# Performance work log

Hardware: AMD Instinct MI355X
Metric: run time of the kernel (lower is better)

## Reference

```python
import jax
import jax.numpy as jnp
from jax import lax

D_MODEL = 1024
BATCH = 4
SEQ = 8192
DEPTH = 4

CHUNK = 64
N_MIXERS = 4
Q_BLOCK = 128
NORM_EPS = 1e-6
D_FF = 4 * D_MODEL

SB_HEADS = 16
SB_HEAD_DIM = D_MODEL // SB_HEADS
HG_HEADS = 8
HG_KEY_DIM = D_MODEL // HG_HEADS
HG_VAL_DIM = D_MODEL // HG_HEADS
RW_HEAD_DIM = 64
RW_HEADS = D_MODEL // RW_HEAD_DIM
RW_DECAY_LORA = 64
RW_AAA_LORA = 64
RW_GATE_LORA = 128
RW_GN_EPS = 64e-5
RW_DECAY_OFFSET = 0.5
SC_WIDTH = 3

N_SB = (DEPTH + N_MIXERS - 1) // N_MIXERS
N_HG = (DEPTH + N_MIXERS - 2) // N_MIXERS
N_RW = (DEPTH + N_MIXERS - 3) // N_MIXERS
N_SC = (DEPTH + N_MIXERS - 4) // N_MIXERS


def rms_norm(x, g):
    xf = x.astype(jnp.float32)
    y = xf * lax.rsqrt(jnp.mean(jnp.square(xf), axis=-1, keepdims=True) + NORM_EPS)
    return (y * g.astype(jnp.float32)).astype(x.dtype)


def squared_relu_mlp(x, w_up, w_down):
    return jnp.square(jax.nn.relu(x @ w_up)) @ w_down


def stick_breaking_mixer(xn, w_qkv, w_out):
    B, S, _ = xn.shape
    qkv = xn @ w_qkv
    q, k, v = jnp.split(qkv, 3, axis=-1)
    heads = lambda t: t.reshape(B, S, SB_HEADS, SB_HEAD_DIM).transpose(0, 2, 1, 3)
    q, k, v = heads(q), heads(k), heads(v)
    scale = SB_HEAD_DIM ** -0.5
    outs = []
    for blk in range(S // Q_BLOCK):
        start = blk * Q_BLOCK
        end = start + Q_BLOCK
        kb, vb = k[:, :, :end], v[:, :, :end]
        z = jnp.einsum('bhqd,bhkd->bhqk', q[:, :, start:end], kb).astype(jnp.float32) * scale
        mask = jnp.arange(end)[None, :] < (start + jnp.arange(Q_BLOCK))[:, None]
        log_rest = jnp.where(mask, jax.nn.log_sigmoid(-z), 0.0)
        suffix = lax.cumsum(log_rest, axis=3, reverse=True) - log_rest
        attn = jnp.where(mask, jnp.exp(jax.nn.log_sigmoid(z) + suffix), 0.0)
        outs.append(jnp.einsum('bhqk,bhkd->bhqd', attn.astype(vb.dtype), vb))
    o = jnp.concatenate(outs, axis=2).transpose(0, 2, 1, 3).reshape(B, S, D_MODEL)
    return o @ w_out


def hgrn_lower_bound(table, layer_idx):
    p = jax.nn.softmax(table.astype(jnp.float32), axis=0)
    c = jnp.cumsum(p, axis=0)
    return c[layer_idx] - c[0]


def hgrn2_mixer(xn, w_in, lb, norm_g, w_out):
    B, S, _ = xn.shape
    nc = S // CHUNK
    proj = (xn @ w_in).astype(jnp.float32)
    q, fz, iv, g = jnp.split(proj, 4, axis=-1)
    q = jax.nn.silu(q)
    log_f = jnp.logaddexp(jnp.log(lb), jnp.log1p(-lb) + jax.nn.log_sigmoid(fz))
    kf = -jnp.expm1(log_f)

    def chunks(t, dim):
        return t.reshape(B, nc, CHUNK, HG_HEADS, dim).transpose(1, 0, 3, 2, 4)

    causal = jnp.tril(jnp.ones((CHUNK, CHUNK), dtype=bool))

    def step(state, inp):
        qc, lfc, kc, vc = inp
        b = lax.cumsum(lfc, axis=2)
        inter = jnp.einsum('bhtk,bhkv->bhtv', qc * jnp.exp(b), state)
        diff = b[:, :, :, None, :] - b[:, :, None, :, :]
        decay = jnp.exp(jnp.where(causal[None, None, :, :, None], diff, -jnp.inf))
        scores = jnp.einsum('bhtk,bhtsk,bhsk->bhts', qc, decay, kc)
        intra = jnp.einsum('bhts,bhsv->bhtv', scores, vc)
        b_last = b[:, :, -1:, :]
        new_state = (jnp.exp(b_last[:, :, 0, :])[..., None] * state
                     + jnp.einsum('bhsk,bhsv->bhkv', kc * jnp.exp(b_last - b), vc))
        return new_state, inter + intra

    s0 = jnp.zeros((B, HG_HEADS, HG_KEY_DIM, HG_VAL_DIM), jnp.float32)
    _, o = lax.scan(step, s0, (chunks(q, HG_KEY_DIM), chunks(log_f, HG_KEY_DIM),
                               chunks(kf, HG_KEY_DIM), chunks(iv, HG_VAL_DIM)))
    o = o.transpose(1, 0, 3, 2, 4).reshape(B, S, HG_HEADS, HG_VAL_DIM)
    o = o * lax.rsqrt(jnp.mean(jnp.square(o), axis=-1, keepdims=True) + NORM_EPS)
    o = o.reshape(B, S, D_MODEL) * norm_g * jax.nn.silu(g)
    return (o @ w_out).astype(xn.dtype)


def rwkv7_mixer(xn, mix, w_in, w0, w1, w2, a0, a1, a2, g1, g2, k_k, k_a, r_k, ln_g, ln_b, w_out):
    B, S, _ = xn.shape
    xf = xn.astype(jnp.float32)
    xx = jnp.pad(xf, ((0, 0), (1, 0), (0, 0)))[:, :S] - xf
    lerp = lambda c: xf + xx * mix[c]
    r = lerp(0) @ w_in[0]
    k = lerp(1) @ w_in[1]
    v = lerp(2) @ w_in[2]
    w_log = -jax.nn.softplus(-(w0 + jnp.tanh(lerp(3) @ w1) @ w2)) - RW_DECAY_OFFSET
    decay = jnp.exp(-jnp.exp(w_log))
    a = jax.nn.sigmoid(a0 + (lerp(4) @ a1) @ a2)
    g = jax.nn.sigmoid(lerp(5) @ g1) @ g2
    heads = lambda t: t.reshape(B, S, RW_HEADS, RW_HEAD_DIM)
    kk = heads(k * k_k)
    kk = kk / jnp.maximum(jnp.linalg.norm(kk, axis=-1, keepdims=True), 1e-12)
    k = k * (1.0 + (a - 1.0) * k_a)
    r_h, k_h, v_h, w_h, a_h = heads(r), heads(k), heads(v), heads(decay), heads(a)
    tm = lambda t: jnp.swapaxes(t, 0, 1)

    def step(state, inp):
        r_t, w_t, k_t, v_t, kk_t, a_t = inp
        sa = jnp.einsum('bhvk,bhk->bhv', state, -kk_t)
        state = (state * w_t[:, :, None, :]
                 + sa[..., None] * (kk_t * a_t)[:, :, None, :]
                 + v_t[..., None] * k_t[:, :, None, :])
        return state, jnp.einsum('bhvk,bhk->bhv', state, r_t)

    s0 = jnp.zeros((B, RW_HEADS, RW_HEAD_DIM, RW_HEAD_DIM), jnp.float32)
    _, y = lax.scan(step, s0, (tm(r_h), tm(w_h), tm(k_h), tm(v_h), tm(kk), tm(a_h)))
    y = jnp.swapaxes(y, 0, 1)
    mu = jnp.mean(y, axis=-1, keepdims=True)
    var = jnp.mean(jnp.square(y - mu), axis=-1, keepdims=True)
    yn = ((y - mu) * lax.rsqrt(var + RW_GN_EPS)).reshape(B, S, D_MODEL) * ln_g + ln_b
    bonus = jnp.sum(r_h * k_h * r_k, axis=-1, keepdims=True) * v_h
    out = (yn + bonus.reshape(B, S, D_MODEL)) * g
    return (out @ w_out).astype(xn.dtype)


def short_conv_mixer(xn, w_in, conv_w, conv_b, w_out):
    bg, cg, hx = jnp.split(xn @ w_in, 3, axis=-1)
    u = cg * hx
    y = lax.conv_general_dilated(u, conv_w[:, None, :].astype(u.dtype), window_strides=(1,),
                                 padding=[(SC_WIDTH - 1, 0)],
                                 dimension_numbers=('NWC', 'WIO', 'NWC'),
                                 feature_group_count=D_MODEL) + conv_b
    return (bg * y) @ w_out


def setup_inputs(seed: int = 0) -> dict:
    key = jax.random.key(seed)
    ks = list(jax.random.split(key, 40))
    nrm = lambda shape, scale: scale * jax.random.normal(ks.pop(), shape, jnp.float32)
    D = D_MODEL
    inv = D ** -0.5
    return {
        'x': nrm((BATCH, SEQ, D), 1.0),
        'norm_mix_g': 1.0 + nrm((DEPTH, D), 0.02),
        'norm_ffn_g': 1.0 + nrm((DEPTH, D), 0.02),
        'ffn_w_up': nrm((DEPTH, D, D_FF), inv),
        'ffn_w_down': nrm((DEPTH, D_FF, D), D_FF ** -0.5),
        'final_norm_g': 1.0 + nrm((D,), 0.02),
        'sb_w_qkv': nrm((N_SB, D, 3 * D), inv),
        'sb_w_out': nrm((N_SB, D, D), inv),
        'hg_w_in': nrm((N_HG, D, 4 * D), inv),
        'hg_lower_bounds': nrm((DEPTH, D), 0.1),
        'hg_norm_g': 1.0 + nrm((N_HG, D), 0.02),
        'hg_w_out': nrm((N_HG, D, D), inv),
        'rw_mix': jax.random.uniform(ks.pop(), (N_RW, 6, D), jnp.float32),
        'rw_w_in': nrm((N_RW, 3, D, D), inv),
        'rw_w0': nrm((N_RW, D), 0.5),
        'rw_w1': nrm((N_RW, D, RW_DECAY_LORA), inv),
        'rw_w2': nrm((N_RW, RW_DECAY_LORA, D), 0.5 * RW_DECAY_LORA ** -0.5),
        'rw_a0': nrm((N_RW, D), 0.1),
        'rw_a1': nrm((N_RW, D, RW_AAA_LORA), inv),
        'rw_a2': nrm((N_RW, RW_AAA_LORA, D), 0.5 * RW_AAA_LORA ** -0.5),
        'rw_g1': nrm((N_RW, D, RW_GATE_LORA), inv),
        'rw_g2': nrm((N_RW, RW_GATE_LORA, D), RW_GATE_LORA ** -0.5),
        'rw_k_k': 0.85 + nrm((N_RW, D), 0.02),
        'rw_k_a': 1.0 + nrm((N_RW, D), 0.02),
        'rw_r_k': nrm((N_RW, RW_HEADS, RW_HEAD_DIM), 0.1),
        'rw_ln_g': 1.0 + nrm((N_RW, D), 0.02),
        'rw_ln_b': nrm((N_RW, D), 0.02),
        'rw_w_out': nrm((N_RW, D, D), inv),
        'sc_w_in': nrm((N_SC, D, 3 * D), inv),
        'sc_conv_w': nrm((N_SC, SC_WIDTH, D), SC_WIDTH ** -0.5),
        'sc_conv_b': nrm((N_SC, D), 0.02),
        'sc_w_out': nrm((N_SC, D, D), inv),
    }


def reference(x, norm_mix_g, norm_ffn_g, ffn_w_up, ffn_w_down, final_norm_g,
              sb_w_qkv, sb_w_out, hg_w_in, hg_lower_bounds, hg_norm_g, hg_w_out,
              rw_mix, rw_w_in, rw_w0, rw_w1, rw_w2, rw_a0, rw_a1, rw_a2, rw_g1, rw_g2,
              rw_k_k, rw_k_a, rw_r_k, rw_ln_g, rw_ln_b, rw_w_out,
              sc_w_in, sc_conv_w, sc_conv_b, sc_w_out):
    h = x
    for i in range(DEPTH):
        m, j = i % N_MIXERS, i // N_MIXERS
        xn = rms_norm(h, norm_mix_g[i])
        if m == 0:
            y = stick_breaking_mixer(xn, sb_w_qkv[j], sb_w_out[j])
        elif m == 1:
            lb = hgrn_lower_bound(hg_lower_bounds, i)
            y = hgrn2_mixer(xn, hg_w_in[j], lb, hg_norm_g[j], hg_w_out[j])
        elif m == 2:
            y = rwkv7_mixer(xn, rw_mix[j], rw_w_in[j], rw_w0[j], rw_w1[j], rw_w2[j],
                            rw_a0[j], rw_a1[j], rw_a2[j], rw_g1[j], rw_g2[j],
                            rw_k_k[j], rw_k_a[j], rw_r_k[j], rw_ln_g[j], rw_ln_b[j], rw_w_out[j])
        else:
            y = short_conv_mixer(xn, sc_w_in[j], sc_conv_w[j], sc_conv_b[j], sc_w_out[j])
        h = h + y
        h = h + squared_relu_mlp(rms_norm(h, norm_ffn_g[i]), ffn_w_up[i], ffn_w_down[i])
    return rms_norm(h, final_norm_g)
```

## Files before the change

kernel.hip:

```cpp
#include <hip/hip_runtime.h>
#include <hip/hip_cooperative_groups.h>
#include <cstdio>
#include <cstdint>
namespace cg = cooperative_groups;
namespace pg8 {
#define PG8_LAS __attribute__((address_space(3)))
typedef unsigned short bf16_t;
typedef short bf16x8 __attribute__((ext_vector_type(8)));
typedef float f32x4 __attribute__((ext_vector_type(4)));
typedef unsigned u32x4 __attribute__((ext_vector_type(4)));
constexpr int BM = 256, BK = 64, HALF = 128, HTB = HALF * BK * 2  , STAGE_BYTES = 8 * HTB, NXCD = 8, WGM = 8;

__host__ __device__ __forceinline__ int lds_byte(int r, int c) { const int st = (r >> 4) * 2 + (c >> 5), rr = r & 15, cc = c & 31, ob = rr * 64 + cc * 2; return st * 1024 + (ob ^ (((ob >> 9) & 1) << 5)); }
__host__ __device__ __forceinline__ void stage_rc(int b, int& R, int& C) { const int st = b / 1024, sb = b % 1024, swz = sb ^ (((sb >> 9) & 1) << 5); R = (st >> 1) * 16 + swz / 64; C = (st & 1) * 32 + (swz % 64) / 2; }
__host__ __device__ __forceinline__ int perm32(int rho) { const int n = rho >> 4, i = rho & 15; return 8 * (i >> 2) + 4 * n + (i & 3); }

struct Unit { int pm, pn; };
struct Gemm { const bf16_t* A; const bf16_t* Bt; int M, N, K; };

struct StaticOrder {
    int nM, nN, nwg, G, c;
    __host__ __device__ void init(int M, int N, int G_, int c_) { nM = M / BM; nN = N / BM; nwg = nM * nN; G = G_; c = c_; }
    __host__ __device__ bool next(int i, Unit& u) const {
        const long L = (long)i * G + c; if (L >= nwg) return false;
// ... 94 lines not shown
                    f32x4 v[2] = {acc[ai][bj][m][0], acc[ai][bj][m][1]};
                    if (lora) {
#pragma unroll
                        for (int n = 0; n < 2; ++n)
#pragma unroll
                            for (int j = 0; j < 4; ++j) {
                                float x = v[n][j];
                                if (bj == 1) x = fast_sigmoid(x);
                                else if (wc < 2) x = 1.0f - 2.0f * __builtin_amdgcn_rcpf(1.0f + __builtin_amdgcn_exp2f(fminf(x, 40.f) * (2.0f * LOG2E)));
                                v[n][j] = x;
                            }
                    }
                    u32x4 w; w.x = cvt_pk_bf16(v[0][0], v[0][1]); w.y = cvt_pk_bf16(v[0][2], v[0][3]); w.z = cvt_pk_bf16(v[1][0], v[1][1]); w.w = cvt_pk_bf16(v[1][2], v[1][3]);
                    *(u32x4*)(rowp + bj * HALF) = w;
                }
            }
    }
};
struct EpiRw2 {
    static constexpr bool PERM = true, AFTER_DRAIN = false;
    bf16_t* WM; size_t offA, offG; const float* w0; const float* a0;
    __device__ __forceinline__ void operator()(const f32x4 (&acc)[2][2][4][2], const Unit& u, int wr, int wc, int fr, int fq) const {
        const int row0 = u.pm * BM + wr * 64 + fr; const int t = u.pn >> 2;
        bf16_t* base = WM + (t == 1 ? offA : (size_t)0) + (t == 2 ? offG : (size_t)0);
        const float* bias = t == 0 ? w0 : a0;
        const int col0 = (u.pn & 3) * BM + wc * 32 + 8 * fq;
        f32x4 bv[2][2];
#pragma unroll
        for (int bj = 0; bj < 2; ++bj)
#pragma unroll
            for (int n = 0; n < 2; ++n) bv[bj][n] = (t < 2) ? *(const f32x4*)(bias + col0 + bj * HALF + 4 * n) : (f32x4){0.f, 0.f, 0.f, 0.f};
#pragma unroll
        for (int ai = 0; ai < 2; ++ai)
#pragma unroll
            for (int m = 0; m < 4; ++m) {
                bf16_t* rowp = base + (size_t)(row0 + ai * HALF + m * 16) * 1024 + col0;
#pragma unroll
                for (int bj = 0; bj < 2; ++bj) {
                    f32x4 v[2] = {acc[ai][bj][m][0], acc[ai][bj][m][1]};
                    if (t < 2) {
                        v[0] += bv[bj][0]; v[1] += bv[bj][1];
#pragma unroll
                        for (int n = 0; n < 2; ++n)
#pragma unroll
                            for (int j = 0; j < 4; ++j) {
                                float x = fast_sigmoid(v[n][j]);
                                if (t == 0) x = 1.0f - __builtin_amdgcn_exp2f(x * (-0.6065306597126334f * LOG2E));
                                v[n][j] = x;
                            }
                    }
                    u32x4 w; w.x = cvt_pk_bf16(v[0][0], v[0][1]); w.y = cvt_pk_bf16(v[0][2], v[0][3]); w.z = cvt_pk_bf16(v[1][0], v[1][1]); w.w = cvt_pk_bf16(v[1][2], v[1][3]);
                    *(u32x4*)(rowp + bj * HALF) = w;
                    asm volatile("" ::: "memory");
                }
            }
    }
};
struct EpiResid {
    static constexpr bool PERM = false, AFTER_DRAIN = false;
    const float* base; float* out; bf16_t* hb; float* rsq;
    __device__ __forceinline__ void operator()(const f32x4 (&acc)[2][2][4][2], const Unit& u, int wr, int wc, int fr, int fq) const {
        const int col0 = u.pn * BM + wc * 32 + 4 * fq;
#pragma unroll
        for (int ai = 0; ai < 2; ++ai) {
            f32x4 pre[4][2][2];
#pragma unroll
            for (int m = 0; m < 4; ++m) { const size_t off = (size_t)(u.pm * BM + ai * HALF + wr * 64 + m * 16 + fr) * 1024 + col0;
#pragma unroll
                for (int bj = 0; bj < 2; ++bj)
#pragma unroll
                    for (int n = 0; n < 2; ++n) pre[m][bj][n] = *(const f32x4*)(base + off + bj * HALF + n * 16); }
#pragma unroll
            for (int m = 0; m < 4; ++m) {
                const int row = u.pm * BM + ai * HALF + wr * 64 + m * 16 + fr; const size_t off = (size_t)row * 1024 + col0;
                float ss = 0.f;
#pragma unroll
                for (int bj = 0; bj < 2; ++bj)
#pragma unroll
                    for (int n = 0; n < 2; ++n) {
                        const f32x4 o = pre[m][bj][n] + acc[ai][bj][m][n];
                        *(f32x4*)(out + off + bj * HALF + n * 16) = o;
                        u32x2 w; w.x = cvt_pk_bf16(o[0], o[1]); w.y = cvt_pk_bf16(o[2], o[3]);
                        if (hb) *(u32x2*)(hb + off + bj * HALF + n * 16) = w;
                        ss += (o[0] * o[0] + o[1] * o[1]) + (o[2] * o[2] + o[3] * o[3]);
                    }
                ss += __shfl_xor(ss, 16); ss += __shfl_xor(ss, 32);
                if (fq == 0) rsq[(size_t)row * 16 + u.pn * 4 + wc] = ss;
            }
        }
    }
};
template <class Epi, class Sched, bool ALIGN_EPI = false, bool SP2 = false>
__device__ __forceinline__ void gemm_phase(PG8_LAS unsigned char* lds, const Gemm g, const Sched& S, const Epi& E) {
    int tid_ = threadIdx.x; asm volatile("" : "+v"(tid_)); const int tid = tid_, wid = __builtin_amdgcn_readfirstlane(tid >> 6), lane = tid & 63, wr = wid >> 2, wc = wid & 3, fr = lane & 15, fq = lane >> 4;
    const int K = g.K, nt = K / BK;
    unsigned voffA[2], voffB[2];
#pragma unroll
    for (int i = 0; i < 2; ++i) { int R, C; stage_rc(tid * 16 + i * 8192, R, C); const int Rb = Epi::PERM ? ((R & ~31) + perm32(R & 31)) : R;
        voffA[i] = (unsigned)(R * K + C) * 2u; voffB[i] = (unsigned)(Rb * K + C) * 2u; }
    const size_t kstep = (size_t)(BK * 2);
    const size_t hstep = (size_t)HALF * K * 2;
    const size_t tstep = 2 * hstep;
    const unsigned ldsw = (unsigned)wid * 1024u;
    const int aoff = lds_byte(wr * 64 + fr, fq * 8), boff = lds_byte(wc * 32 + fr, fq * 8);
#define PG8_SA(b, h) (((b) * 2 + (h)) * HTB)
#define PG8_SB(b, h) ((4 + (b) * 2 + (h)) * HTB)
#define PG8_STAGE(bufoff, gbase, voff) do { _Pragma("unroll") for (int _i = 0; _i < 2; ++_i) \
        __builtin_amdgcn_global_load_lds((const unsigned*)((const char*)(gbase) + (voff)[_i]), (PG8_LAS unsigned*)(lds + (bufoff) + ldsw + _i * 8192), 16, 0, 0); } while (0)
#define PG8_LDA(dst, b, h) do { _Pragma("unroll") for (int m = 0; m < 4; ++m) _Pragma("unroll") for (int k = 0; k < 2; ++k) dst[m][k] = *(const PG8_LAS bf16x8*)(lds + PG8_SA(b, h) + aoff + m * 2048 + k * 1024); } while (0)
#define PG8_LDB(dst, b, h) do { _Pragma("unroll") for (int n = 0; n < 2; ++n) _Pragma("unroll") for (int k = 0; k < 2; ++k) dst[n][k] = *(const PG8_LAS bf16x8*)(lds + PG8_SB(b, h) + boff + n * 2048 + k * 1024); } while (0)
#define PG8_MMA(ai, bj, At, Bt) do { __builtin_amdgcn_s_setprio(1); _Pragma("unroll") for (int m = 0; m < 4; ++m) _Pragma("unroll") for (int n = 0; n < 2; ++n) _Pragma("unroll") for (int k = 0; k < 2; ++k) \
        acc[ai][bj][m][n] = __builtin_amdgcn_mfma_f32_16x16x32_bf16(Bt[n][k], At[m][k], acc[ai][bj][m][n], 0, 0, 0); __builtin_amdgcn_s_setprio(0); } while (0)
#define PG8_WAIT_V(n) asm volatile("s_waitcnt vmcnt(" #n ")" ::: "memory")
#define PG8_WAIT_L(n) asm volatile("s_waitcnt lgkmcnt(" #n ")" ::: "memory")
#define PG8_BAR __builtin_amdgcn_s_barrier()
#define PG8_SCHED __builtin_amdgcn_sched_barrier(0)
    Unit cur, nxt; int ui = 0;
    if (!S.next(0, cur)) return;
    f32x4 acc[2][2][4][2];
#pragma unroll
    for (int a = 0; a < 2; ++a)
#pragma unroll
        for (int b = 0; b < 2; ++b)
#pragma unroll
            for (int m = 0; m < 4; ++m)
#pragma unroll
                for (int n = 0; n < 2; ++n) acc[a][b][m][n] = (f32x4){0.f, 0.f, 0.f, 0.f};
    bf16x8 At[4][2], B0[2][2], B1[2][2];
    const char* cA = (const char*)g.A + (size_t)cur.pm * tstep; const char* cB = (const char*)g.Bt + (size_t)cur.pn * tstep;
    S.a_ready(cur);
    if constexpr (SP2) {
        PG8_STAGE(PG8_SB(0, 0), cB, voffB); PG8_STAGE(PG8_SB(0, 1), cB + hstep, voffB); PG8_STAGE(PG8_SA(0, 0), cA, voffA); PG8_STAGE(PG8_SA(0, 1), cA + hstep, voffA);
        if (wr == 1) PG8_BAR;
        PG8_WAIT_V(2); PG8_BAR;
        PG8_STAGE(PG8_SB(1, 0), cB + kstep, voffB); PG8_STAGE(PG8_SA(1, 0), cA + kstep, voffA); PG8_STAGE(PG8_SB(1, 1), cB + hstep + kstep, voffB);
        PG8_WAIT_V(6); PG8_BAR;
    } else {
        PG8_STAGE(PG8_SB(0, 0), cB, voffB); PG8_STAGE(PG8_SA(0, 0), cA, voffA); PG8_STAGE(PG8_SB(0, 1), cB + hstep, voffB); PG8_STAGE(PG8_SA(0, 1), cA + hstep, voffA);
        if (wr == 1) PG8_BAR;
        PG8_WAIT_V(4); PG8_BAR;
        PG8_STAGE(PG8_SB(1, 0), cB + kstep, voffB); PG8_STAGE(PG8_SA(1, 0), cA + kstep, voffA); PG8_STAGE(PG8_SB(1, 1), cB + hstep + kstep, voffB);
        PG8_WAIT_V(6); PG8_BAR;
    }
    for (;;) {
        const bool has_next = S.next(ui + 1, nxt);
        const char* nA = has_next ? (const char*)g.A + (size_t)nxt.pm * tstep : cA; const char* nB = has_next ? (const char*)g.Bt + (size_t)nxt.pn * tstep : cB;
        for (int t = 0; t < nt; t += 2) {
            const bool last = (t == nt - 2);
            const char* a1 = cA + (size_t)(t + 1) * kstep;
            const char* a2 = last ? nA : cA + (size_t)(t + 2) * kstep; const char* b2 = last ? nB : cB + (size_t)(t + 2) * kstep;
            const char* a3 = a2 + kstep; const char* b3 = b2 + kstep;
            if (last && has_next) S.a_ready(nxt);
            if constexpr (SP2) {
            PG8_LDB(B0, 0, 0); PG8_LDB(B1, 0, 1); PG8_SCHED; PG8_LDA(At, 0, 0); PG8_STAGE(PG8_SA(1, 1), a1 + hstep, voffA);
            PG8_WAIT_V(8); PG8_WAIT_L(0); PG8_BAR; PG8_MMA(0, 0, At, B0); PG8_MMA(0, 1, At, B1); PG8_BAR; PG8_SCHED;
            PG8_LDA(At, 0, 1); PG8_STAGE(PG8_SB(0, 0), b2, voffB); PG8_STAGE(PG8_SB(0, 1), b2 + hstep, voffB); PG8_STAGE(PG8_SA(0, 0), a2, voffA);
            PG8_WAIT_V(8); PG8_WAIT_L(0); PG8_BAR; PG8_MMA(1, 0, At, B0); PG8_MMA(1, 1, At, B1); PG8_BAR; PG8_SCHED;
            PG8_LDB(B0, 1, 0); PG8_LDB(B1, 1, 1); PG8_SCHED; PG8_LDA(At, 1, 0); PG8_STAGE(PG8_SA(0, 1), a2 + hstep, voffA);
            PG8_WAIT_V(8); PG8_WAIT_L(0); PG8_BAR; PG8_MMA(0, 0, At, B0); PG8_MMA(0, 1, At, B1); PG8_BAR; PG8_SCHED;
            PG8_LDA(At, 1, 1); PG8_STAGE(PG8_SB(1, 0), b3, voffB); PG8_STAGE(PG8_SB(1, 1), b3 + hstep, voffB); PG8_STAGE(PG8_SA(1, 0), a3, voffA);
            PG8_WAIT_V(8); PG8_WAIT_L(0); PG8_BAR; PG8_MMA(1, 0, At, B0); PG8_MMA(1, 1, At, B1); PG8_BAR; PG8_SCHED;
            } else {
            PG8_LDB(B0, 0, 0); PG8_SCHED; PG8_LDA(At, 0, 0); PG8_STAGE(PG8_SA(1, 1), a1 + hstep, voffA);
            PG8_WAIT_L(8); PG8_BAR; PG8_WAIT_L(0); PG8_MMA(0, 0, At, B0); PG8_BAR; PG8_SCHED;
            PG8_LDB(B1, 0, 1); PG8_STAGE(PG8_SB(0, 0), b2, voffB);
            PG8_BAR; PG8_WAIT_L(0); PG8_MMA(0, 1, At, B1); PG8_BAR;
// ... 267 lines not shown
        }
#undef HGL_LOAD
#pragma unroll
        for (int kt = 0; kt < 8; ++kt) {
#pragma unroll
            for (int i = 0; i < 4; ++i) SL[((size_t)(bh * 8 + seg) * 128 + 16 * kt + 4 * fq + i) * 128 + 16 * w + fr] = S[kt][i];
            if (w == 0 && fr == 0) *(f32x4*)(DT + (size_t)(bh * 8 + seg) * 128 + 16 * kt + 4 * fq) = DTt[kt];
        }
    }
}
__device__ __forceinline__ void hg_out(const bf16* QT, const bf16* KTL, const bf16* KT, const bf16* IV, const float* DB, const float* SL, const float* DT, const float* norm_g, bf16* SGO, LAS unsigned char* lds) {
    int tid_ = threadIdx.x; asm volatile("" : "+v"(tid_)); const int tid = tid_, lane = tid & 63, w = __builtin_amdgcn_readfirstlane(tid >> 6), fr = lane & 15, fq = lane >> 4;
    LAS float* ssb = (LAS float*)lds;
    for (int unit = blockIdx.x; unit < 256; unit += gridDim.x) {
        const int seg = unit & 7, bh = unit >> 3, h = bh & 7, b = bh >> 3;
        f32x4 S[8];
#pragma unroll
        for (int kt = 0; kt < 8; ++kt) S[kt] = (f32x4){0.f, 0.f, 0.f, 0.f};
        for (int j = 0; j < seg; ++j) {
#pragma unroll
            for (int kt = 0; kt < 8; ++kt) {
                const f32x4 dt = *(const f32x4*)(DT + (size_t)(bh * 8 + j) * 128 + 16 * kt + 4 * fq);
#pragma unroll
                for (int i = 0; i < 4; ++i) S[kt][i] = S[kt][i] * dt[i] + SL[((size_t)(bh * 8 + j) * 128 + 16 * kt + 4 * fq + i) * 128 + 16 * w + fr];
            }
        }
        const float ng = norm_g[128 * h + 16 * w + fr];
        const size_t m0 = (size_t)b * SEQ + (size_t)seg * 1024;
        v2u qn[8], kn[8];
        { const bf16* qp = QT + (m0 + fr) * 1024 + 128 * h + 4 * fq; const bf16* kp = KTL + (m0 + fr) * 1024 + 128 * h + 4 * fq;
#pragma unroll
          for (int x = 0; x < 8; ++x) { qn[x] = *(const v2u*)(qp + 16 * x); kn[x] = *(const v2u*)(kp + 16 * x); } }
        unsigned short vn[4], gn[4];
        { const bf16* vp = IV + (m0 + 4 * fq) * 1024 + 128 * h + 16 * w + fr; const bf16* gq = SGO + (m0 + 4 * fq) * 1024 + 128 * h + 16 * w + fr;
          vn[0] = vp[0]; vn[1] = vp[1024]; vn[2] = vp[2048]; vn[3] = vp[3072]; gn[0] = gq[0]; gn[1] = gq[1024]; gn[2] = gq[2048]; gn[3] = gq[3072]; }
        for (int ci = 0; ci < 64; ++ci) {
            const size_t chunk = (m0 >> 4) + ci, mrow = m0 + 16 * ci;
            v2u ktv[8]; f32x4 dv[8];
#pragma unroll
            for (int kt = 0; kt < 8; ++kt) { ktv[kt] = *(const v2u*)(KT + (chunk * 1024 + 128 * h + 16 * kt + fr) * 16 + 4 * fq); dv[kt] = *(const f32x4*)(DB + chunk * 1024 + 128 * h + 16 * kt + 4 * fq); }
            const unsigned v0 = vn[0], v1 = vn[1], v2 = vn[2], v3 = vn[3];
            bf16* gp = SGO + (mrow + 4 * fq) * 1024 + 128 * h + 16 * w + fr;
            const float sg0 = bf1(gn[0]), sg1 = bf1(gn[1]), sg2 = bf1(gn[2]), sg3 = bf1(gn[3]);
            { const size_t mn = m0 + 16 * (ci + 1 < 64 ? ci + 1 : ci); const bf16* vp = IV + (mn + 4 * fq) * 1024 + 128 * h + 16 * w + fr; const bf16* gq = SGO + (mn + 4 * fq) * 1024 + 128 * h + 16 * w + fr;
              if (ci + 1 < 64) { vn[0] = vp[0]; vn[1] = vp[1024]; vn[2] = vp[2048]; vn[3] = vp[3072]; gn[0] = gq[0]; gn[1] = gq[1024]; gn[2] = gq[2048]; gn[3] = gq[3072]; } }
            v2u qc[8], kc[8];
#pragma unroll
            for (int x = 0; x < 8; ++x) { qc[x] = qn[x]; kc[x] = kn[x]; }
            { const size_t mn = m0 + 16 * (ci + 1 < 64 ? ci + 1 : ci); const bf16* qp = QT + (mn + fr) * 1024 + 128 * h + 4 * fq; const bf16* kp = KTL + (mn + fr) * 1024 + 128 * h + 4 * fq;
#pragma unroll
              for (int x = 0; x < 8; ++x) { qn[x] = *(const v2u*)(qp + 16 * x); kn[x] = *(const v2u*)(kp + 16 * x); } }
            const bf16x8 vb = mk8(v0 | (v1 << 16), v2 | (v3 << 16), 0u, 0u);
            f32x4 pt = (f32x4){0.f, 0.f, 0.f, 0.f};
#pragma unroll
            for (int p = 0; p < 4; ++p) pt = __builtin_amdgcn_mfma_f32_16x16x32_bf16(mk8(kc[2 * p].x, kc[2 * p].y, kc[2 * p + 1].x, kc[2 * p + 1].y), mk8(qc[2 * p].x, qc[2 * p].y, qc[2 * p + 1].x, qc[2 * p + 1].y), pt, 0, 0, 0);
#pragma unroll
            for (int i = 0; i < 4; ++i) if (4 * fq + i > fr) pt[i] = 0.f;
            f32x4 o = (f32x4){0.f, 0.f, 0.f, 0.f};
#pragma unroll
            for (int p = 0; p < 4; ++p) {
                const bf16x8 sb = mk8(pk2(S[2 * p][0], S[2 * p][1]), pk2(S[2 * p][2], S[2 * p][3]), pk2(S[2 * p + 1][0], S[2 * p + 1][1]), pk2(S[2 * p + 1][2], S[2 * p + 1][3]));
                o = __builtin_amdgcn_mfma_f32_16x16x32_bf16(mk8(qc[2 * p].x, qc[2 * p].y, qc[2 * p + 1].x, qc[2 * p + 1].y), sb, o, 0, 0, 0);
            }
            o = __builtin_amdgcn_mfma_f32_16x16x32_bf16(mk8(pk2(pt[0], pt[1]), pk2(pt[2], pt[3]), 0u, 0u), vb, o, 0, 0, 0);
#pragma unroll
            for (int kt = 0; kt < 8; ++kt) { S[kt] = __builtin_amdgcn_mfma_f32_16x16x32_bf16(mk8(ktv[kt].x, ktv[kt].y, 0u, 0u), vb, S[kt], 0, 0, 0); S[kt] = S[kt] * dv[kt]; }
            LAS float* sb_ = ssb + (ci & 1) * 128;
#pragma unroll
            for (int i = 0; i < 4; ++i) { const float ss = row16_sum(o[i] * o[i]); if (fr == 0) sb_[(4 * fq + i) * 8 + w] = ss; }
            __syncthreads();
            const float sgv[4] = {sg0, sg1, sg2, sg3};
#pragma unroll
            for (int i = 0; i < 4; ++i) {
                const f32x4 a0 = *(const LAS f32x4*)(sb_ + (4 * fq + i) * 8), a1 = *(const LAS f32x4*)(sb_ + (4 * fq + i) * 8 + 4);
                const float tot = ((a0[0] + a0[1]) + (a0[2] + a0[3])) + ((a1[0] + a1[1]) + (a1[2] + a1[3]));
                const float r = 1.0f / sqrtf(tot * (1.0f / 128.0f) + 1e-6f);
                gp[(size_t)i * 1024] = (bf16)f2bf(o[i] * r * ng * sgv[i]);
            }
        }
        __syncthreads();
    }
}

__device__ __forceinline__ void rw_prep(const float* h, const float* rs, const float* g, bf16* A2, int gw, int ngw, int lane) {
    for (int it = gw; it < M / 2; it += ngw) {
        const int m = 2 * it, t = m & (SEQ - 1);
        const int mp = t ? m - 1 : m;
        f32x4 x[3][4], pr[3];
#pragma unroll
        for (int u = 0; u < 3; ++u) { const int mm = u == 0 ? mp : m + u - 1; pr[u] = *(const f32x4*)(rs + (size_t)mm * 16 + 4 * (lane & 3));
#pragma unroll
            for (int j = 0; j < 4; ++j) x[u][j] = *(const f32x4*)(h + (size_t)mm * 1024 + 4 * lane + 256 * j); }
        float r3[3];
#pragma unroll
        for (int u = 0; u < 3; ++u) { float s = (pr[u][0] + pr[u][1]) + (pr[u][2] + pr[u][3]); s += dpp_f<0xB1>(s); s += dpp_f<0x4E>(s); r3[u] = 1.0f / sqrtf(s * (1.0f / 1024.0f) + 1e-6f); }
        if (t == 0) r3[0] = 0.f;
#pragma unroll
        for (int j = 0; j < 4; ++j) {
            const int c = 4 * lane + 256 * j;
            const f32x4 gc = *(const f32x4*)(g + c);
            const f32x4 xp = x[0][j] * gc * r3[0], x0 = x[1][j] * gc * r3[1], x1 = x[2][j] * gc * r3[2];
            const f32x4 d0 = xp - x0, d1 = x0 - x1;
            v2u o;
            o.x = pk2(x0[0], x0[1]); o.y = pk2(x0[2], x0[3]); *(v2u*)(A2 + (size_t)m * 2048 + c) = o;
            o.x = pk2(d0[0], d0[1]); o.y = pk2(d0[2], d0[3]); *(v2u*)(A2 + (size_t)m * 2048 + 1024 + c) = o;
            o.x = pk2(x1[0], x1[1]); o.y = pk2(x1[2], x1[3]); *(v2u*)(A2 + (size_t)(m + 1) * 2048 + c) = o;
            o.x = pk2(d1[0], d1[1]); o.y = pk2(d1[2], d1[3]); *(v2u*)(A2 + (size_t)(m + 1) * 2048 + 1024 + c) = o;
        }
    }
}
constexpr int RWS_AH = 0, RWS_RB = 2048, RWS_KGT = 4096, RWS_BGT = 6144, RWS_G15 = 8192, RWS_KNI = 8448, RWS_WVI = 9472, RWS_VCI = 10496, RWS_SLOT = 11264;
constexpr int RWT_AB = 0, RWT_BT = 2048, RWT_KT = 4096, RWT_ABT = 6144, RWT_NM = 0  , RWT_TM = 2048  , RWT_BYTES = 8192;
__device__ __forceinline__ int rwz(int k) { return (k & ~7) | ((k & 7) ^ ((k >> 3) & 7)); }
constexpr int RW_NSLOT = 9, RW_NPROD = 7, RW_RING = RW_NSLOT * RWS_SLOT, RW_FLAGS = RW_RING + RW_NPROD * RWT_BYTES;
struct RwRaw4 { v2u r[4], k[4], wm[4], a[4]; unsigned short v[4]; };
__device__ __forceinline__ void rw_load4(RwRaw4& x, const bf16* R, const bf16* K, const bf16* V, const bf16* WM, const bf16* A, size_t m, int ch, int vch) {
#pragma unroll
    for (int j = 0; j < 4; ++j) { const size_t off = (m + j) * 1024 + ch;
        x.r[j] = *(const v2u*)(R + off); x.k[j] = *(const v2u*)(K + off); x.wm[j] = *(const v2u*)(WM + off); x.a[j] = *(const v2u*)(A + off); x.v[j] = V[(m + j) * 1024 + vch]; }
}
__device__ __forceinline__ bf16x8 lds_op16(const LAS unsigned char* mtx, int row, int kbyte) { return *(const LAS bf16x8*)(mtx + row * 128 + kbyte); }
__device__ __forceinline__ v2u lds_8(const LAS unsigned char* p) { return *(const LAS v2u*)p; }
__device__ __forceinline__ void rw_scan(const bf16* R, const bf16* K, const bf16* V, const bf16* WM, const bf16* A, const float* k_k, const float* k_a, bf16* Y, LAS unsigned char* lds) {
    int tid_ = threadIdx.x; asm volatile("" : "+v"(tid_)); const int tid = tid_, lane = tid & 63, w = __builtin_amdgcn_readfirstlane(tid >> 6);
    const int fr = lane & 15, fq = lane >> 4;
    constexpr int NCH = SEQ / 16;
    for (int unit = blockIdx.x; unit < 256; unit += gridDim.x) {
        const int rg = unit & 3, h = (unit >> 2) & 15, b = unit >> 6;
        const size_t row0 = (size_t)b * SEQ;
        volatile LAS unsigned* flg = (volatile LAS unsigned*)(lds + RW_FLAGS);
        if (tid < 16) flg[tid] = 0u;
        __syncthreads();
        if (w >= 1) {
            const int pw = w - 1, ch = 64 * h + 4 * fr, vch = 64 * h + 16 * rg + fr;
            LAS unsigned char* tmp = lds + RW_RING + pw * RWT_BYTES;
            const f32x4 kkc = *(const f32x4*)(k_k + ch), kac = *(const f32x4*)(k_a + ch);
            RwRaw4 nx; rw_load4(nx, R, K, V, WM, A, row0 + 16 * pw + 4 * fq, ch, vch);
            for (int cj = pw; cj < NCH; cj += RW_NPROD) {
                {
                    const RwRaw4 cu = nx;
                    { const int cn = cj + RW_NPROD < NCH ? cj + RW_NPROD : cj; rw_load4(nx, R, K, V, WM, A, row0 + 16 * (size_t)cn + 4 * fq, ch, vch); }
                    while ((int)flg[RW_NSLOT] < cj - (RW_NSLOT - 1)) __builtin_amdgcn_s_sleep(2);
                    asm volatile("" ::: "memory");
                    LAS unsigned char* slot = lds + (cj % RW_NSLOT) * RWS_SLOT;
                    f32x4 wv[4], kk[4], km[4], be[4], rr[4];
#pragma unroll
                    for (int j = 0; j < 4; ++j) {
                        const f32x4 r = bf4(cu.r[j]), k = bf4(cu.k[j]), wm = bf4(cu.wm[j]), a = bf4(cu.a[j]);
                        const f32x4 kr = k * kkc;
                        const float n2 = row16_sum((kr[0] * kr[0] + kr[1] * kr[1]) + (kr[2] * kr[2] + kr[3] * kr[3]));
                        const float inv = 1.0f / fmaxf(sqrtf(n2), 1e-12f);
                        kk[j] = kr * inv; be[j] = kk[j] * a; km[j] = k * (1.0f + (a - 1.0f) * kac); wv[j] = 1.0f - wm; rr[j] = r;
                    }
                    f32x4 g[4]; g[0] = wv[0]; g[1] = g[0] * wv[1]; g[2] = g[1] * wv[2]; g[3] = g[2] * wv[3];
                    f32x4 pre = (f32x4){1.f, 1.f, 1.f, 1.f}, all = (f32x4){1.f, 1.f, 1.f, 1.f};
#pragma unroll
                    for (int x = 0; x < 4; ++x) {
                        const float t0 = __shfl(g[3][x], fr), t1 = __shfl(g[3][x], 16 + fr), t2 = __shfl(g[3][x], 32 + fr), t3 = __shfl(g[3][x], 48 + fr);
                        float p = 1.f; if (fq > 0) p *= t0; if (fq > 1) p *= t1; if (fq > 2) p *= t2;
                        pre[x] = p; all[x] = (t0 * t1) * (t2 * t3);
                    }
                    unsigned kgp[4][2], bgp[4][2], abp[4][2];
                    float kgt[4][4], bgt[4][4], abt[4][4];
#pragma unroll
                    for (int j = 0; j < 4; ++j) {
                        const f32x4 Gs = pre * g[j], Gm = j ? pre * g[j - 1] : pre;
                        f32x4 ginv; ginv[0] = __builtin_amdgcn_rcpf(Gs[0]); ginv[1] = __builtin_amdgcn_rcpf(Gs[1]); ginv[2] = __builtin_amdgcn_rcpf(Gs[2]); ginv[3] = __builtin_amdgcn_rcpf(Gs[3]);
                        const f32x4 alb = kk[j] * Gm, rb = rr[j] * Gs, bet = be[j] * ginv, ktl = km[j] * ginv;
                        const int s = 4 * fq + j;
                        v2u o;
                        o.x = pk2(alb[0], alb[1]); o.y = pk2(alb[2], alb[3]); *(LAS v2u*)(tmp + RWT_AB + s * 128 + 8 * fr) = o;
                        o.x = pk2(bet[0], bet[1]); o.y = pk2(bet[2], bet[3]); *(LAS v2u*)(tmp + RWT_BT + s * 128 + 8 * fr) = o;
                        o.x = pk2(ktl[0], ktl[1]); o.y = pk2(ktl[2], ktl[3]); *(LAS v2u*)(tmp + RWT_KT + s * 128 + 8 * fr) = o;
                        o.x = pk2(rb[0], rb[1]); o.y = pk2(rb[2], rb[3]); *(LAS v2u*)(slot + RWS_RB + s * 128 + 8 * fr) = o;
#pragma unroll
// ... 234 lines not shown
        } else {
            XB_SPIN(xb_ld(&bar[XB_XGEN(b.x)]) == gen, bar);
            __builtin_amdgcn_fence(__ATOMIC_ACQUIRE, "agent");
            asm volatile("s_waitcnt vmcnt(0)" ::: "memory");
        }
    }
    __syncthreads();
}

struct Args { const float* in[32]; float* out; unsigned char* ws; };
#define PHASE_VARS \
    unsigned char* ws = a.ws; float* out = a.out; asm volatile("" : "+s"(ws), "+s"(out)); \
    int tid = threadIdx.x; asm volatile("" : "+v"(tid)); \
    const int lane = tid & 63, wave = __builtin_amdgcn_readfirstlane(tid >> 6); \
    const int G = gridDim.x, gw = blockIdx.x * NWAVES + wave, ngw = G * NWAVES, gt = blockIdx.x * NTHR + tid, ngt = G * NTHR; \
    float* RS = (float*)(ws + WS_RS); float* LBK = (float*)(ws + WS_LBK); \
    bf16* WA = (bf16*)(ws + WS_WA); bf16* WB = (bf16*)(ws + WS_WB); bf16* WO = (bf16*)(ws + WS_WO); bf16* WUP = (bf16*)(ws + WS_WUP); bf16* WDN = (bf16*)(ws + WS_WDN); \
    bf16* HB = (bf16*)(ws + WS_HB); \
    bf16* B0 = (bf16*)(ws + WS_BIG); bf16* B1 = (bf16*)(ws + WS_BIG + SLOT); bf16* B2 = (bf16*)(ws + WS_BIG + 2 * SLOT); bf16* B3 = (bf16*)(ws + WS_BIG + 3 * SLOT); \
    bf16* B4 = (bf16*)(ws + WS_BIG + 4 * SLOT); bf16* B5 = (bf16*)(ws + WS_BIG + 5 * SLOT); bf16* B5b = (bf16*)(ws + WS_BIG + 5 * SLOT + 16 * MiB); \
    LAS float* scr = (LAS float*)(lds + wave * 16384); \
    (void)lane; (void)gw; (void)ngw; (void)gt; (void)ngt; (void)RS; (void)LBK; (void)WA; (void)WB; (void)WO; (void)WUP; (void)WDN; (void)HB; (void)B0; (void)B1; (void)B2; (void)B3; (void)B4; (void)B5; (void)B5b; (void)scr; (void)out; (void)G;
constexpr size_t SLOT_E = SLOT / 2;

__global__ void __launch_bounds__(NTHR, 2) fwd_megakernel(Args a) {
    extern __shared__ __attribute__((aligned(16))) unsigned char lds_raw[];
    cg::grid_group grid = cg::this_grid();
    LAS unsigned char* lds = (LAS unsigned char*)lds_raw;
    volatile LAS unsigned* xb_st = (volatile LAS unsigned*)(lds + LDS_BYTES - 64);
    if (threadIdx.x < 2) xb_st[threadIdx.x] = 0u;
    __syncthreads();
    const XcdBarrier xbar = xcd_barrier_post((unsigned*)(a.ws + WS_BAR), xb_st);

#pragma nounroll
    for (int layer = 0; layer < 4; ++layer) {
        for (int rp_ = 0; rp_ < REP_PRO; ++rp_) { PHASE_VARS
        const float* gmix = a.in[1] + layer * 1024; const float* gffn = a.in[2] + layer * 1024;
        conv_mat(a.in[3] + (size_t)layer * D * FF, D, FF, WUP, D, 0, 0, gffn, scr, gw, ngw, lane);
        conv_mat(a.in[4] + (size_t)layer * D * FF, FF, D, WDN, FF, 0, 0, nullptr, scr, gw, ngw, lane);
        if (layer == 0) {
            conv_mat(a.in[6], D, 3 * D, WA, D, 0, 0, gmix, scr, gw, ngw, lane);
            conv_mat(a.in[7], D, D, WO, D, 0, 0, nullptr, scr, gw, ngw, lane);
            for (int m0 = gw; m0 < M; m0 += 4 * ngw) {
                f32x4 v[4][4];
#pragma unroll
                for (int u = 0; u < 4; ++u) { const int ml = m0 + u * ngw < M ? m0 + u * ngw : m0; const f32x4* xr = (const f32x4*)(a.in[0] + (size_t)ml * 1024) + lane;
#pragma unroll
                    for (int j = 0; j < 4; ++j) v[u][j] = xr[64 * j]; }
#pragma unroll
                for (int u = 0; u < 4; ++u) { const int m = m0 + u * ngw; if (m >= M) break; float ss = 0.f;
#pragma unroll
                    for (int j = 0; j < 4; ++j) { ss += (v[u][j][0] * v[u][j][0] + v[u][j][1] * v[u][j][1]) + (v[u][j][2] * v[u][j][2] + v[u][j][3] * v[u][j][3]);
                        v2u w; w.x = pk2(v[u][j][0], v[u][j][1]); w.y = pk2(v[u][j][2], v[u][j][3]); *(v2u*)(HB + (size_t)m * 1024 + 4 * lane + 256 * j) = w; }
                    ss = wave_sum(ss);
                    if (lane < 16) RS[(size_t)m * 16 + lane] = lane == 0 ? ss : 0.f; }
            }
        } else if (layer == 1) {
            conv_mat(a.in[8], D, 4 * D, WA, D, 0, 0, gmix, scr, gw, ngw, lane);
            conv_mat(a.in[11], D, D, WO, D, 0, 0, nullptr, scr, gw, ngw, lane);
            for (int c = gt; c < 1024; c += ngt) {
                const float* tb = a.in[9]; const float t0 = tb[c], t1 = tb[1024 + c], t2 = tb[2048 + c], t3 = tb[3072 + c];
                const float mx = fmaxf(fmaxf(t0, t1), fmaxf(t2, t3));
                const float e0 = expf(t0 - mx), e1 = expf(t1 - mx), e2 = expf(t2 - mx), e3 = expf(t3 - mx);
                LBK[c] = 1.0f - e1 / (e0 + e1 + e2 + e3);
            }
        } else if (layer == 2) {
            const float* mix = a.in[12];
#pragma nounroll
            for (int j = 0; j < 3; ++j) {
                conv_mat(a.in[13] + (size_t)j * D * D, D, D, WA, 2048, 1024 * j, 0, nullptr, scr, gw, ngw, lane);
                conv_mat(a.in[13] + (size_t)j * D * D, D, D, WA, 2048, 1024 * j, 1024, mix + 1024 * j, scr, gw, ngw, lane);
            }
            conv_mat(a.in[15], D, 64, WA, 2048, 3072, 0, nullptr, scr, gw, ngw, lane); conv_mat(a.in[15], D, 64, WA, 2048, 3072, 1024, mix + 3 * 1024, scr, gw, ngw, lane);
            conv_mat(a.in[18], D, 64, WA, 2048, 3136, 0, nullptr, scr, gw, ngw, lane); conv_mat(a.in[18], D, 64, WA, 2048, 3136, 1024, mix + 4 * 1024, scr, gw, ngw, lane);
            conv_mat(a.in[20], D, 128, WA, 2048, 3200, 0, nullptr, scr, gw, ngw, lane); conv_mat(a.in[20], D, 128, WA, 2048, 3200, 1024, mix + 5 * 1024, scr, gw, ngw, lane);
            conv_mat(a.in[27], D, D, WO, D, 0, 0, nullptr, scr, gw, ngw, lane);
            for (int idx = gt; idx < 256 * 3072; idx += ngt) {
                const int k = idx / 3072, n = idx - k * 3072, grp = n >> 10, nn = n & 1023; float v = 0.f;
                if (grp == 0) { if (k < 64) v = a.in[16][k * 1024 + nn]; }
                else if (grp == 1) { if (k >= 64 && k < 128) v = a.in[19][(k - 64) * 1024 + nn]; }
                else { if (k >= 128) v = a.in[21][(k - 128) * 1024 + nn]; }
                WB[(size_t)n * 256 + k] = (bf16)f2bf(v);
            }
            rw_prep(out, RS, gmix, B0, gw, ngw, lane);
        } else {
            conv_mat(a.in[28], D, 3 * D, WA, D, 0, 0, gmix, scr, gw, ngw, lane);
            conv_mat(a.in[31], D, D, WO, D, 0, 0, nullptr, scr, gw, ngw, lane);
        }
        }
        if (layer == 0) grid.sync();
        else GRID_SYNC();

        if (layer == 0 || layer == 3) {
            { PHASE_VARS
            pg8::Gemm g{HB, WA, M, 3 * D, D}; pg8::StaticOrder S; S.init(M, 3 * D, G, (int)blockIdx.x);
            pg8::EpiAct<0> E{B0, 1024, 1024, SLOT_E, RS, layer == 0 ? 0.125f * LOG2E_F : 1.0f, nullptr};
            for (int r_ = 0; r_ < REP_IN; ++r_) pg8::gemm_phase<pg8::EpiAct<0>, pg8::StaticOrder, true, true>(lds, g, S, E); }
            GRID_SYNC();
            { PHASE_VARS
            if (layer == 0) { for (int r_ = 0; r_ < REP_ATT; ++r_) attn_phase(B0, B1, B2, B3, gw, ngw, lane); }
            else { for (int r_ = 0; r_ < REP_SC; ++r_) sc_conv(B0, B1, B2, a.in[29], a.in[30], B3, gt, ngt); } }
        } else if (layer == 1) {
            { PHASE_VARS
            pg8::Gemm g{HB, WA, M, 4 * D, D}; pg8::StaticOrder S; S.init(M, 4 * D, G, (int)blockIdx.x);
            pg8::EpiAct<2> E{B0, 1024, 1024, SLOT_E, RS, 1.0f, LBK};
            for (int r_ = 0; r_ < REP_IN; ++r_) pg8::gemm_phase<pg8::EpiAct<2>, pg8::StaticOrder, true, true>(lds, g, S, E); }
            GRID_SYNC();
            { PHASE_VARS
            hg_local(B0, B1, B4, B2, (float*)B5, (float*)(ws + WS_BIG + 5 * SLOT + 8 * MiB), (float*)(ws + WS_BIG + 5 * SLOT + 24 * MiB)); }
            GRID_SYNC();
            { PHASE_VARS
            hg_out(B0, B1, B4, B2, (const float*)B5, (const float*)(ws + WS_BIG + 5 * SLOT + 8 * MiB), (const float*)(ws + WS_BIG + 5 * SLOT + 24 * MiB), a.in[10], B3, lds); }
        } else {
            { PHASE_VARS
              pg8::Gemm g{B0, WA, M, 3328, 2048}; pg8::StaticOrder S; S.init(M, 3328, G, (int)blockIdx.x);
              pg8::EpiRw1 E{B2, SLOT_E, B5};
              for (int r_ = 0; r_ < REP_G1; ++r_) pg8::gemm_phase<pg8::EpiRw1, pg8::StaticOrder, true, true>(lds, g, S, E); }
            GRID_SYNC();
            { PHASE_VARS
              int k256 = 256; asm volatile("" : "+s"(k256));
              pg8::Gemm g{B5, WB, M, 3 * D, k256}; pg8::StaticOrder S; S.init(M, 3 * D, G, (int)blockIdx.x);
              pg8::EpiRw2 E{B0, SLOT_E, 5 * SLOT_E + 8 * MiB, a.in[14], a.in[17]};
              for (int r_ = 0; r_ < REP_G2; ++r_) pg8::gemm_phase<pg8::EpiRw2, pg8::StaticOrder, true, true>(lds, g, S, E); }
            GRID_SYNC();
            { PHASE_VARS
            for (int r_ = 0; r_ < REP_RW; ++r_) rw_scan(B2, B3, B4, B0, B1, a.in[22], a.in[23], HB, lds); }
            GRID_SYNC();
            { PHASE_VARS
            rw_post(HB, B2, B3, B4, B1, B5b, a.in[23], a.in[24], a.in[25], a.in[26], gw, ngw, lane); }
        }
        GRID_SYNC();
        { PHASE_VARS
          const bf16* mix_out = (layer == 2) ? B2 : B3;
          pg8::Gemm g{mix_out, WO, M, D, D}; pg8::StaticOrder S; S.init(M, D, G, (int)blockIdx.x);
#pragma nounroll
          for (int r_ = 0; r_ < REP_OUT; ++r_) {
          pg8::EpiResid E{layer == 0 ? a.in[0] : out, r_ + 1 < REP_OUT ? (float*)B4 : out, HB, RS};
          pg8::gemm_phase<pg8::EpiResid, pg8::StaticOrder, true, true>(lds, g, S, E); } }
        GRID_SYNC();
        { PHASE_VARS
          pg8::Gemm g{HB, WUP, M, FF, D}; pg8::StaticOrder S; S.init(M, FF, G, (int)blockIdx.x);
          pg8::EpiAct<1> E{B0, FF, 0, 0, RS, 1.0f, nullptr};
#pragma nounroll
          for (int r_ = 0; r_ < REP_UP; ++r_) pg8::gemm_phase<pg8::EpiAct<1>, pg8::StaticOrder, true, true>(lds, g, S, E); }
        GRID_SYNC();
        { PHASE_VARS
          pg8::Gemm g{B0, WDN, M, D, FF}; pg8::StaticOrder S; S.init(M, D, G, (int)blockIdx.x);
#pragma nounroll
          for (int r_ = 0; r_ < REP_DN; ++r_) {
          pg8::EpiResid E{out, r_ + 1 < REP_DN ? (float*)B4 : out, (layer == 1 || layer == 3) ? (bf16*)nullptr : HB, RS};
          pg8::gemm_phase<pg8::EpiResid, pg8::StaticOrder, true, true>(lds, g, S, E); } }
        GRID_SYNC();
    }
    { PHASE_VARS
    const f32x4* gr = (const f32x4*)(a.in[5]) + lane;
    const f32x4 g0 = gr[0], g1 = gr[64], g2 = gr[128], g3 = gr[192];
    for (int m0 = gw; m0 < M; m0 += 4 * ngw) {
        f32x4 v[4][4]; f32x4 pr[4];
#pragma unroll
        for (int u = 0; u < 4; ++u) { const int m = m0 + u * ngw < M ? m0 + u * ngw : m0; const f32x4* xr = (const f32x4*)(out + (size_t)m * 1024) + lane;
            pr[u] = *(const f32x4*)(RS + (size_t)m * 16 + 4 * (lane & 3));
#pragma unroll
            for (int j = 0; j < 4; ++j) v[u][j] = xr[64 * j]; }
#pragma unroll
        for (int u = 0; u < 4; ++u) { const int m = m0 + u * ngw; if (m >= M) break; f32x4* xr = (f32x4*)(out + (size_t)m * 1024) + lane;
            float s = (pr[u][0] + pr[u][1]) + (pr[u][2] + pr[u][3]); s += dpp_f<0xB1>(s); s += dpp_f<0x4E>(s);
            const float r = 1.0f / sqrtf(s * (1.0f / 1024.0f) + 1e-6f);
            xr[0] = v[u][0] * r * g0; xr[64] = v[u][1] * r * g1; xr[128] = v[u][2] * r * g2; xr[192] = v[u][3] * r * g3; }
    } }
}

extern "C" void kernel_launch(void* const* d_in, const int* in_sizes, int n_in, void* d_out, int out_size, void* d_ws, size_t ws_size, hipStream_t stream) {
    static int grid = 0;
    if (grid == 0) {
        if (n_in != 32 || out_size != M * D || ws_size < WS_END) { fprintf(stderr, "kernel_launch: unexpected shapes (n_in %d out %d ws %zu)\n", n_in, out_size, ws_size); grid = -1; return; }
        int dev = 0, cus = 0, per_cu = 0;
        hipGetDevice(&dev); hipDeviceGetAttribute(&cus, hipDeviceAttributeMultiprocessorCount, dev);
        hipFuncSetAttribute((const void*)fwd_megakernel, hipFuncAttributeMaxDynamicSharedMemorySize, LDS_BYTES);
        hipOccupancyMaxActiveBlocksPerMultiprocessor(&per_cu, (const void*)fwd_megakernel, NTHR, LDS_BYTES);
        if (per_cu < 1) { fprintf(stderr, "kernel_launch: occupancy query says %d blocks per CU\n", per_cu); per_cu = 1; }
        (void)hipGetLastError();
        grid = cus * per_cu;
    }
    if (grid < 0) return;
    if (hipMemsetAsync((char*)d_ws + WS_BAR, 0, WS_BAR_BYTES, stream) != hipSuccess) { fprintf(stderr, "kernel_launch: memset of the barrier words failed\n"); return; }
    Args a{};
    for (int i = 0; i < 32; ++i) a.in[i] = (const float*)d_in[i];
    a.out = (float*)d_out; a.ws = (unsigned char*)d_ws;
    void* args[] = {&a};
    hipError_t e = hipLaunchCooperativeKernel((const void*)fwd_megakernel, dim3(grid), dim3(NTHR), args, LDS_BYTES, stream);
    if (e != hipSuccess) fprintf(stderr, "cooperative launch failed: %s (grid %d)\n", hipGetErrorString(e), grid);
}
```

Measured before the change: 5.558 ms.

## Keep residual stream in bf16 only, dropping fp32 residual buffer

```diff
diff --git a/kernel.hip b/kernel.hip
--- a/kernel.hip
+++ b/kernel.hip
@@ -200,6 +200,42 @@
                         *(f32x4*)(out + off + bj * HALF + n * 16) = o;
                         u32x2 w; w.x = cvt_pk_bf16(o[0], o[1]); w.y = cvt_pk_bf16(o[2], o[3]);
                         if (hb) *(u32x2*)(hb + off + bj * HALF + n * 16) = w;
+                        ss += (o[0] * o[0] + o[1] * o[1]) + (o[2] * o[2] + o[3] * o[3]);
+                    }
+                ss += __shfl_xor(ss, 16); ss += __shfl_xor(ss, 32);
+                if (fq == 0) rsq[(size_t)row * 16 + u.pn * 4 + wc] = ss;
+            }
+        }
+    }
+};
+
+struct EpiResidB {
+    static constexpr bool PERM = false, AFTER_DRAIN = false;
+    bf16_t* hb; float* rsq;
+    __device__ __forceinline__ void operator()(const f32x4 (&acc)[2][2][4][2], const Unit& u, int wr, int wc, int fr, int fq) const {
+        const int col0 = u.pn * BM + wc * 32 + 4 * fq;
+#pragma unroll
+        for (int ai = 0; ai < 2; ++ai) {
+            u32x2 pre[2][4][2][2];
+#pragma unroll
+            for (int m = 0; m < 4; ++m) { const size_t off = (size_t)(u.pm * BM + ai * HALF + wr * 64 + m * 16 + fr) * 1024 + col0;
+#pragma unroll
+                for (int bj = 0; bj < 2; ++bj)
+#pragma unroll
+                    for (int n = 0; n < 2; ++n) pre[ai][m][bj][n] = *(const u32x2*)(hb + off + bj * HALF + n * 16); }
+#pragma unroll
+            for (int m = 0; m < 4; ++m) {
+                const int row = u.pm * BM + ai * HALF + wr * 64 + m * 16 + fr; const size_t off = (size_t)row * 1024 + col0;
+                float ss = 0.f;
+#pragma unroll
+                for (int bj = 0; bj < 2; ++bj)
+#pragma unroll
+                    for (int n = 0; n < 2; ++n) {
+                        const u32x2 p = pre[ai][m][bj][n];
+                        f32x4 o; o[0] = __builtin_bit_cast(float, p.x << 16); o[1] = __builtin_bit_cast(float, p.x & 0xffff0000u); o[2] = __builtin_bit_cast(float, p.y << 16); o[3] = __builtin_bit_cast(float, p.y & 0xffff0000u);
+                        o = o + acc[ai][bj][m][n];
+                        u32x2 w; w.x = cvt_pk_bf16(o[0], o[1]); w.y = cvt_pk_bf16(o[2], o[3]);
+                        *(u32x2*)(hb + off + bj * HALF + n * 16) = w;
                         ss += (o[0] * o[0] + o[1] * o[1]) + (o[2] * o[2] + o[3] * o[3]);
                     }
                 ss += __shfl_xor(ss, 16); ss += __shfl_xor(ss, 32);
@@ -633,7 +669,7 @@
     }
 }
 
-__device__ __forceinline__ void rw_prep(const float* h, const float* rs, const float* g, bf16* A2, int gw, int ngw, int lane) {
+__device__ __forceinline__ void rw_prep(const bf16* h, const float* rs, const float* g, bf16* A2, int gw, int ngw, int lane) {
     for (int it = gw; it < M / 2; it += ngw) {
         const int m = 2 * it, t = m & (SEQ - 1);
         const int mp = t ? m - 1 : m;
@@ -641,7 +677,7 @@
 #pragma unroll
         for (int u = 0; u < 3; ++u) { const int mm = u == 0 ? mp : m + u - 1; pr[u] = *(const f32x4*)(rs + (size_t)mm * 16 + 4 * (lane & 3));
 #pragma unroll
-            for (int j = 0; j < 4; ++j) x[u][j] = *(const f32x4*)(h + (size_t)mm * 1024 + 4 * lane + 256 * j); }
+            for (int j = 0; j < 4; ++j) x[u][j] = bf4(*(const v2u*)(h + (size_t)mm * 1024 + 4 * lane + 256 * j)); }
         float r3[3];
 #pragma unroll
         for (int u = 0; u < 3; ++u) { float s = (pr[u][0] + pr[u][1]) + (pr[u][2] + pr[u][3]); s += dpp_f<0xB1>(s); s += dpp_f<0x4E>(s); r3[u] = 1.0f / sqrtf(s * (1.0f / 1024.0f) + 1e-6f); }
@@ -1042,7 +1078,7 @@
                 else { if (k >= 128) v = a.in[21][(k - 128) * 1024 + nn]; }
                 WB[(size_t)n * 256 + k] = (bf16)f2bf(v);
             }
-            rw_prep(out, RS, gmix, B0, gw, ngw, lane);
+            rw_prep(HB, RS, gmix, B0, gw, ngw, lane);
         } else {
             conv_mat(a.in[28], D, 3 * D, WA, D, 0, 0, gmix, scr, gw, ngw, lane);
             conv_mat(a.in[31], D, D, WO, D, 0, 0, nullptr, scr, gw, ngw, lane);
@@ -1084,19 +1120,17 @@
               for (int r_ = 0; r_ < REP_G2; ++r_) pg8::gemm_phase<pg8::EpiRw2, pg8::StaticOrder, true, true>(lds, g, S, E); }
             GRID_SYNC();
             { PHASE_VARS
-            for (int r_ = 0; r_ < REP_RW; ++r_) rw_scan(B2, B3, B4, B0, B1, a.in[22], a.in[23], HB, lds); }
+            for (int r_ = 0; r_ < REP_RW; ++r_) rw_scan(B2, B3, B4, B0, B1, a.in[22], a.in[23], (bf16*)out, lds); }
             GRID_SYNC();
             { PHASE_VARS
-            rw_post(HB, B2, B3, B4, B1, B5b, a.in[23], a.in[24], a.in[25], a.in[26], gw, ngw, lane); }
+            rw_post((const bf16*)out, B2, B3, B4, B1, B5b, a.in[23], a.in[24], a.in[25], a.in[26], gw, ngw, lane); }
         }
         GRID_SYNC();
         { PHASE_VARS
           const bf16* mix_out = (layer == 2) ? B2 : B3;
           pg8::Gemm g{mix_out, WO, M, D, D}; pg8::StaticOrder S; S.init(M, D, G, (int)blockIdx.x);
-#pragma nounroll
-          for (int r_ = 0; r_ < REP_OUT; ++r_) {
-          pg8::EpiResid E{layer == 0 ? a.in[0] : out, r_ + 1 < REP_OUT ? (float*)B4 : out, HB, RS};
-          pg8::gemm_phase<pg8::EpiResid, pg8::StaticOrder, true, true>(lds, g, S, E); } }
+          pg8::EpiResidB E{HB, RS};
+          pg8::gemm_phase<pg8::EpiResidB, pg8::StaticOrder, true, true>(lds, g, S, E); }
         GRID_SYNC();
         { PHASE_VARS
           pg8::Gemm g{HB, WUP, M, FF, D}; pg8::StaticOrder S; S.init(M, FF, G, (int)blockIdx.x);
@@ -1106,10 +1140,8 @@
         GRID_SYNC();
         { PHASE_VARS
           pg8::Gemm g{B0, WDN, M, D, FF}; pg8::StaticOrder S; S.init(M, D, G, (int)blockIdx.x);
-#pragma nounroll
-          for (int r_ = 0; r_ < REP_DN; ++r_) {
-          pg8::EpiResid E{out, r_ + 1 < REP_DN ? (float*)B4 : out, (layer == 1 || layer == 3) ? (bf16*)nullptr : HB, RS};
-          pg8::gemm_phase<pg8::EpiResid, pg8::StaticOrder, true, true>(lds, g, S, E); } }
+          pg8::EpiResidB E{HB, RS};
+          pg8::gemm_phase<pg8::EpiResidB, pg8::StaticOrder, true, true>(lds, g, S, E); }
         GRID_SYNC();
     }
     { PHASE_VARS
@@ -1118,10 +1150,10 @@
     for (int m0 = gw; m0 < M; m0 += 4 * ngw) {
         f32x4 v[4][4]; f32x4 pr[4];
 #pragma unroll
-        for (int u = 0; u < 4; ++u) { const int m = m0 + u * ngw < M ? m0 + u * ngw : m0; const f32x4* xr = (const f32x4*)(out + (size_t)m * 1024) + lane;
+        for (int u = 0; u < 4; ++u) { const int m = m0 + u * ngw < M ? m0 + u * ngw : m0;
             pr[u] = *(const f32x4*)(RS + (size_t)m * 16 + 4 * (lane & 3));
 #pragma unroll
-            for (int j = 0; j < 4; ++j) v[u][j] = xr[64 * j]; }
+            for (int j = 0; j < 4; ++j) v[u][j] = bf4(*(const v2u*)(HB + (size_t)m * 1024 + 4 * lane + 256 * j)); }
 #pragma unroll
         for (int u = 0; u < 4; ++u) { const int m = m0 + u * ngw; if (m >= M) break; f32x4* xr = (f32x4*)(out + (size_t)m * 1024) + lane;
             float s = (pr[u][0] + pr[u][1]) + (pr[u][2] + pr[u][3]); s += dpp_f<0xB1>(s); s += dpp_f<0x4E>(s);
```

Result: faster. 5.374 ms (-3.3%).
